# Optimization experiments

Measured on AMD Instinct MI355X. Metric: run time of the kernel, lower is better.

## Reference

```python
import math
import numpy as np
import jax
import jax.numpy as jnp
from jax import lax

D_MODEL = 1024
BATCH = 2
SEQ = 16384
DEPTH = 4

CTX_LEN = 256
GRID_W = 64
N_MIXERS = 4
GROUP_W = D_MODEL // N_MIXERS
D_FF = 4 * D_MODEL
NORM_EPS = 1e-6

S5_CH = 16
S5_GROUPS = GROUP_W // S5_CH
S5_STATE = 64
S5_DT_MIN = 1e-3
S5_DT_MAX = 1e-1

ML_HEADS = 4
ML_DH = GROUP_W // ML_HEADS
ML_CHUNK = 128
ML_CONV = 3

DA_HEADS = 4
DA_DQK = GROUP_W // (2 * DA_HEADS)
DA_DV = 2 * DA_DQK
Q_BLOCK = 128
ROPE_BASE = 10000.0

GLA_HEADS = 4
GLA_DK = GROUP_W // (2 * GLA_HEADS)
GLA_DV = GROUP_W // GLA_HEADS
GLA_RANK = 16
GLA_TAU = 16.0
GLA_CHUNK = 16

IN_WIDTHS = (
    GROUP_W,
    GROUP_W, GROUP_W, GROUP_W, GROUP_W, 4 * ML_HEADS,
    GROUP_W, GROUP_W, GROUP_W,
    GLA_HEADS * GLA_DK, GLA_HEADS * GLA_DK, GROUP_W, GROUP_W, 2 * GLA_RANK,
)
IN_DIM = sum(IN_WIDTHS)


F32 = jnp.float32


def rms_norm(x, g):
    xf = x.astype(F32)
    y = xf * lax.rsqrt(jnp.mean(xf * xf, axis=-1, keepdims=True) + NORM_EPS)
    return y * g.astype(F32)


def split_cols(z):
    idx = np.cumsum(IN_WIDTHS)[:-1].tolist()
    return jnp.split(z, idx, axis=-1)


def to_heads(t, n_heads, dh):
    return t.astype(F32).reshape(t.shape[0], t.shape[1], n_heads, dh).transpose(0, 2, 1, 3)


def merge_heads(t):
    b, h, l, d = t.shape
    return t.transpose(0, 2, 1, 3).reshape(b, l, h * d)


def rev(t, d, axis):
    return jnp.flip(t, axis=axis) if d == 1 else t


def short_conv(x, w, b):
    pad = w.shape[0] // 2
    y = lax.conv_general_dilated(x, w[:, None, :].astype(x.dtype), window_strides=(1,), padding=[(pad, pad)],
                                 dimension_numbers=('NWC', 'WIO', 'NWC'), feature_group_count=x.shape[-1])
    return y + b


def axial_rope(n_tok, dim):
    rows = n_tok // GRID_W
    row = jnp.repeat(jnp.arange(rows, dtype=F32), GRID_W)
    col = jnp.tile(jnp.arange(GRID_W, dtype=F32), rows)
    n_freq = dim // 4
    inv = ROPE_BASE ** (-jnp.arange(n_freq, dtype=F32) / n_freq)
    ang = jnp.concatenate([row[:, None] * inv, col[:, None] * inv], axis=-1)
    return jnp.cos(ang), jnp.sin(ang)


def apply_rope(x, cos, sin):
    c = cos[None, :, None, None, :]
    s = sin[None, :, None, None, :]
    x1, x2 = x[..., 0::2], x[..., 1::2]
    return jnp.stack([x1 * c - x2 * s, x1 * s + x2 * c], axis=-1).reshape(x.shape)


def s5_discretize(lam_re, lam_im, log_step, b_re, b_im):
    lam_re, lam_im = lam_re.astype(F32), lam_im.astype(F32)
    b_re, b_im = b_re.astype(F32), b_im.astype(F32)
    dt = jnp.exp(log_step.astype(F32))[:, None]
    mag = jnp.exp(lam_re * dt)
    lb_re, lb_im = mag * jnp.cos(lam_im * dt), mag * jnp.sin(lam_im * dt)
    den = lam_re * lam_re + lam_im * lam_im
    fr = ((lb_re - 1.0) * lam_re + lb_im * lam_im) / den
    fi = (lb_im * lam_re - (lb_re - 1.0) * lam_im) / den
    bb_re = fr[..., None] * b_re - fi[..., None] * b_im
    bb_im = fr[..., None] * b_im + fi[..., None] * b_re
    return lb_re, lb_im, bb_re, bb_im


def complex_linear_combine(e1, e2):
    a1r, a1i, b1r, b1i = e1
    a2r, a2i, b2r, b2i = e2
    return (a2r * a1r - a2i * a1i, a2r * a1i + a2i * a1r,
            a2r * b1r - a2i * b1i + b2r, a2r * b1i + a2i * b1r + b2i)


def s5_scan(u, lb_re, lb_im, bb_re, bb_im, h0_re, h0_im):
    bu_re = jnp.einsum('blgh,gph->blgp', u, bb_re)
    bu_im = jnp.einsum('blgh,gph->blgp', u, bb_im)
    bu_re = bu_re.at[:, 0].add(lb_re * h0_re - lb_im * h0_im)
    bu_im = bu_im.at[:, 0].add(lb_re * h0_im + lb_im * h0_re)
    a_re = jnp.broadcast_to(lb_re, bu_re.shape)
    a_im = jnp.broadcast_to(lb_im, bu_im.shape)
    _, _, h_re, h_im = lax.associative_scan(complex_linear_combine, (a_re, a_im, bu_re, bu_im), axis=1)
    return h_re, h_im


def s5_readout(h_re, h_im, c_re, c_im):
    return (jnp.einsum('blgp,ghp->blgh', h_re, c_re.astype(F32))
            - jnp.einsum('blgp,ghp->blgh', h_im, c_im.astype(F32)))


def s5_direction(u_ctx, u_lat, lam_re, lam_im, log_step, b_re, b_im, c_re, c_im, d, need_ctx):
    lb_re, lb_im, bb_re, bb_im = s5_discretize(lam_re, lam_im, log_step, b_re, b_im)
    uc, ul = rev(u_ctx, d, 1), rev(u_lat, d, 1)
    zero = jnp.zeros((uc.shape[0], S5_GROUPS, S5_STATE), F32)
    hc_re, hc_im = s5_scan(uc, lb_re, lb_im, bb_re, bb_im, zero, zero)
    hl_re, hl_im = s5_scan(ul, lb_re, lb_im, bb_re, bb_im, hc_re[:, -1], hc_im[:, -1])
    y_lat = rev(s5_readout(hl_re, hl_im, c_re, c_im), d, 1)
    y_ctx = rev(s5_readout(hc_re, hc_im, c_re, c_im), d, 1) if need_ctx else None
    return y_ctx, y_lat


def s5_mixer(u_ctx, u_lat, p, need_ctx):
    def grouped(u):
        return u.astype(F32).reshape(u.shape[0], u.shape[1], S5_GROUPS, S5_CH)
    uc, ul = grouped(u_ctx), grouped(u_lat)
    outs = [s5_direction(uc, ul, p['s5_lam_re'][d], p['s5_lam_im'][d], p['s5_log_step'][d],
                         p['s5_b_re'][d], p['s5_b_im'][d], p['s5_c_re'][d], p['s5_c_im'][d], d, need_ctx)
            for d in range(2)]
    d_skip = p['s5_d'].reshape(S5_GROUPS, S5_CH)

    def glu(y, u):
        y = (y + d_skip * u).reshape(u.shape[0], u.shape[1], GROUP_W)
        g = jax.nn.gelu(y)
        return g * jax.nn.sigmoid(g @ p['s5_glu_w'] + p['s5_glu_b'])

    y_lat = glu(outs[0][1] + outs[1][1], ul)
    y_ctx = glu(outs[0][0] + outs[1][0], uc) if need_ctx else None
    return y_ctx, y_lat


def mlstm_chunked(q, k, v, ig, lf, state, chunk, need_out):
    bsz, nh, n_tok, dh = q.shape
    nc = n_tok // chunk
    qc = q.reshape(bsz, nh, nc, chunk, dh)
    kc = k.reshape(bsz, nh, nc, chunk, dh)
    vc = v.reshape(bsz, nh, nc, chunk, dh)
    igc = ig.reshape(bsz, nh, nc, chunk)
    bcum = jnp.cumsum(lf.reshape(bsz, nh, nc, chunk), axis=-1)
    btot = bcum[..., -1]
    w = btot[..., None] - bcum + igc
    g = jnp.max(w, axis=-1)
    e = jnp.exp(w - g[..., None])
    c_chunk = jnp.einsum('bhcs,bhcsv,bhcsk->bhcvk', e, vc, kc)
    n_chunk = jnp.einsum('bhcs,bhcsk->bhck', e, kc)

    def step(carry, inp):
        c_st, n_st, m_st = carry
        bt, gt, ct, nt = inp
        m_new = jnp.maximum(bt + m_st, gt)
        a = jnp.exp(bt + m_st - m_new)
        s = jnp.exp(gt - m_new)
        c_new = a[..., None, None] * c_st + s[..., None, None] * ct
        n_new = a[..., None] * n_st + s[..., None] * nt
        return (c_new, n_new, m_new), (c_st, n_st, m_st)

    mv = lambda t: jnp.moveaxis(t, 2, 0)
    final, (c_prev, n_prev, m_prev) = lax.scan(step, state, (mv(btot), mv(g), mv(c_chunk), mv(n_chunk)))
    if not need_out:
        return None, final
    c_prev = jnp.moveaxis(c_prev, 0, 2)
    n_prev = jnp.moveaxis(n_prev, 0, 2)
    m_prev = jnp.moveaxis(m_prev, 0, 2)

    lower = jnp.tril(jnp.ones((chunk, chunk), bool))
    dmat = jnp.where(lower, bcum[..., :, None] - bcum[..., None, :] + igc[..., None, :], -jnp.inf)
    inter = bcum + m_prev[..., None]
    m_t = jnp.maximum(inter, jnp.max(dmat, axis=-1))
    sc = jnp.einsum('bhctd,bhcsd->bhcts', qc, kc) * jnp.exp(dmat - m_t[..., None])
    a_int = jnp.exp(inter - m_t)
    num = (jnp.einsum('bhcts,bhcsv->bhctv', sc, vc)
           + a_int[..., None] * jnp.einsum('bhcvk,bhctk->bhctv', c_prev, qc))
    den = jnp.sum(sc, axis=-1) + a_int * jnp.einsum('bhck,bhctk->bhct', n_prev, qc)
    h = num / jnp.maximum(jnp.abs(den), jnp.exp(-m_t))[..., None]
    return h.reshape(bsz, nh, n_tok, dh), final


def mlstm_prep(q_in, k_in, v, gates, p):
    bsz, n_tok = q_in.shape[:2]
    qk = jax.nn.silu(short_conv(jnp.concatenate([q_in, k_in], axis=-1).astype(F32), p['ml_conv_w'], p['ml_conv_b']))
    q, k = jnp.split(qk, 2, axis=-1)
    gt = (gates + p['ml_gate_b']).astype(F32).reshape(bsz, n_tok, 4, ML_HEADS).transpose(0, 2, 3, 1)
    ig = gt[:, 0::2]
    lf = jax.nn.log_sigmoid(gt[:, 1::2])
    return (to_heads(q, ML_HEADS, ML_DH), to_heads(k, ML_HEADS, ML_DH) * ML_DH ** -0.5,
            to_heads(v, ML_HEADS, ML_DH), ig, lf)


def mlstm_mixer(zc, zl, p, need_ctx):
    cq, ck, cv, cig, clf = mlstm_prep(zc[0], zc[1], zc[2], zc[4], p)
    lq, lk, lv, lig, llf = mlstm_prep(zl[0], zl[1], zl[2], zl[4], p)
    bsz = lq.shape[0]
    zero = (jnp.zeros((bsz, ML_HEADS, ML_DH, ML_DH), F32), jnp.zeros((bsz, ML_HEADS, ML_DH), F32),
            jnp.zeros((bsz, ML_HEADS), F32))
    h_lat, h_ctx = 0.0, 0.0
    for d in range(2):
        hc, st = mlstm_chunked(rev(cq, d, 2), rev(ck, d, 2), rev(cv, d, 2), rev(cig[:, d], d, 2),
                               rev(clf[:, d], d, 2), zero, ML_CHUNK, need_ctx)
        hl, _ = mlstm_chunked(rev(lq, d, 2), rev(lk, d, 2), rev(lv, d, 2), rev(lig[:, d], d, 2),
                              rev(llf[:, d], d, 2), st, ML_CHUNK, True)
        h_lat = h_lat + rev(hl, d, 2)
        if need_ctx:
            h_ctx = h_ctx + rev(hc, d, 2)
    gain = p['ml_norm_g'].reshape(ML_HEADS, 1, ML_DH)

    def finish(h, o):
        return jax.nn.sigmoid(o.astype(F32)) * merge_heads(rms_norm(h, gain))

    y_ctx = finish(h_ctx, zc[3]) if need_ctx else None
    return y_ctx, finish(h_lat, zl[3])


def diff_attention_mixer(zc, zl, p, layer_idx, need_ctx):
    def heads_qk(t):
        return t.astype(F32).reshape(t.shape[0], t.shape[1], DA_HEADS, 2, DA_DQK)

    def heads_v(t):
        return t.astype(F32).reshape(t.shape[0], t.shape[1], DA_HEADS, DA_DV)

    scale = DA_DQK ** -0.5
    bsz, n_tok = zl[0].shape[:2]
# ... rest of the reference not shown
```

## Files before the change

### kernel.hip

```cpp
#include <hip/hip_runtime.h>
#include <hip/hip_cooperative_groups.h>
#include <stdint.h>
#include <stdio.h>
namespace cg = cooperative_groups;

#ifndef MEGA
#define MEGA 1
#endif
#define PROBE 0

#define NT 256
typedef unsigned short ushort_t;
using bf16x8 = __attribute__((ext_vector_type(8))) short;
using f32x4 = __attribute__((ext_vector_type(4))) float;
using f32x16 = __attribute__((ext_vector_type(16))) float;
typedef float f2 __attribute__((ext_vector_type(2)));

constexpr int B_ = 2, SEQ = 16384, CTX = 256, TOK = SEQ + CTX, NTOK = B_ * TOK, DM = 1024, DEPTH = 4;
constexpr int IND = 2864, INDP = 2944, DFF = 4096, NCH = 130;
constexpr int MLST_SZ = 4224;
constexpr int GLST_SZ = 2112;
constexpr int SMEM_BYTES = 66 * 1024 + 16;

constexpr int ZC_S5U = 0, ZC_MLQ = 256, ZC_MLK = 512, ZC_MLV = 768, ZC_MLO = 1024, ZC_MLG = 1280;
constexpr int ZC_DAQ = 1296, ZC_DAK = 1552, ZC_DAV = 1808;
constexpr int ZC_GLQ = 2064, ZC_GLK = 2192, ZC_GLV = 2320, ZC_GLR = 2576, ZC_GLA = 2832;

struct Params {
  const float *x, *c, *ctx, *c_ctx, *ada_w, *ada_b, *norm1_g, *norm2_g, *w_in, *s5_lam_re, *s5_lam_im, *s5_log_step,
      *s5_b_re, *s5_b_im, *s5_c_re, *s5_c_im, *s5_d, *s5_glu_w, *s5_glu_b, *ml_conv_w, *ml_conv_b, *ml_gate_b,
      *ml_norm_g, *da_lam, *da_norm_g, *gla_alpha_w, *gla_alpha_b, *gla_norm_g, *w_out, *mlp_w1, *mlp_w2, *final_norm_g;
  float* out;
  float* xres;
  ushort_t* z;
  ushort_t* mix;
  ushort_t* hidden;
  ushort_t *wt_in, *wt_out, *w1t, *w2t, *glut;
  ushort_t* mlqk;
  ushort_t* s5g;
  float* mlst;
  float* mod;
  ushort_t* h;
  float* alpha;
  float* gates;
  float* s5st;
  float* glast;
  ushort_t* vt;
  unsigned* qctr;
};

__device__ __forceinline__ int ltid() { int t = threadIdx.x; asm volatile("" : "+v"(t)); return t; }
__device__ __forceinline__ int launder_s(int x) { asm volatile("" : "+s"(x)); return x; }
__device__ __forceinline__ float bf2f(ushort_t u) { return __uint_as_float(((unsigned)u) << 16); }
__device__ __forceinline__ ushort_t f2bf(float f) {
  unsigned u = __float_as_uint(f);
  u += 0x7fffu + ((u >> 16) & 1u);
  return (ushort_t)(u >> 16);
}
__device__ __forceinline__ unsigned pack2(float a, float b) {
  typedef __bf16 bf2_t __attribute__((ext_vector_type(2)));
  typedef float f2_t __attribute__((ext_vector_type(2)));
  f2_t v = {a, b};
  return __builtin_bit_cast(unsigned, __builtin_convertvector(v, bf2_t));
}
__device__ __forceinline__ float wave_sum(float v) {
#pragma unroll
  for (int o = 32; o; o >>= 1) v += __shfl_xor(v, o);
  return v;
}
__device__ __forceinline__ float sigmoidf_(float x) { return 1.f / (1.f + __expf(-x)); }
__device__ __forceinline__ float logsigmoidf_(float x) { return fminf(x, 0.f) - log1pf(__expf(-fabsf(x))); }
__device__ __forceinline__ void unpack8(uint4 v, float* f) {
  f[0] = __uint_as_float(v.x << 16); f[1] = __uint_as_float(v.x & 0xffff0000u);
  f[2] = __uint_as_float(v.y << 16); f[3] = __uint_as_float(v.y & 0xffff0000u);
  f[4] = __uint_as_float(v.z << 16); f[5] = __uint_as_float(v.z & 0xffff0000u);
  f[6] = __uint_as_float(v.w << 16); f[7] = __uint_as_float(v.w & 0xffff0000u);
}
__device__ __forceinline__ int dir_chunk(int d, int c) { return d == 0 ? c : (c < 2 ? 1 - c : 131 - c); }

__device__ void phase_init(const Params& P, int bid, int nblk, char* smem) {
  const int tid = ltid();
  if (bid == 0 && tid < 2 * DEPTH) P.qctr[tid] = 0u;
  size_t total4 = (size_t)NTOK * 256;
  for (size_t i = (size_t)bid * NT + tid; i < total4; i += (size_t)nblk * NT) {
    int r = (int)(i >> 8), c4 = (int)(i & 255);
    int b = r / TOK, t = r % TOK;
    const float4* src = (t < CTX) ? (const float4*)(P.ctx + ((size_t)(b * CTX + t)) * DM)
                                  : (const float4*)(P.x + ((size_t)(b * SEQ + t - CTX)) * DM);
    ((float4*)P.xres)[i] = src[c4];
  }
  float* sv = (float*)smem;
  float* red = sv + 3072;
  for (int i = tid; i < 3072; i += NT) {
    int row = i >> 10, k = i & 1023;
    float v = (row < 2) ? P.c[row * DM + k] : P.c_ctx[k];
    sv[i] = v / (1.f + expf(-v));
  }
  __syncthreads();
  for (int item = bid; item < 4 * 96; item += nblk) {
    int l = item / 96, cgp = item % 96;
    int jj = tid & 63, kq = tid >> 6;
    int col = cgp * 64 + jj;
    const float* w = P.ada_w + (size_t)l * DM * 6144 + col;
    float a0 = 0, a1 = 0, a2 = 0;
    for (int k = kq * 256; k < kq * 256 + 256; ++k) {
      float wv = w[(size_t)k * 6144];
      a0 += sv[k] * wv; a1 += sv[1024 + k] * wv; a2 += sv[2048 + k] * wv;
    }
    red[(kq * 3 + 0) * 64 + jj] = a0; red[(kq * 3 + 1) * 64 + jj] = a1; red[(kq * 3 + 2) * 64 + jj] = a2;
    __syncthreads();
    if (tid < 192) {
      int row = tid >> 6;
      float s = red[(0 * 3 + row) * 64 + jj] + red[(1 * 3 + row) * 64 + jj] + red[(2 * 3 + row) * 64 + jj] +
                red[(3 * 3 + row) * 64 + jj] + P.ada_b[l * 6144 + col];
      P.mod[(l * 3 + row) * 6144 + col] = s;
    }
    __syncthreads();
  }
}

__device__ void conv_tile(const float* __restrict__ W, int Nsrc, int K, ushort_t* Wt, int kt, int nt, int Nvalid, float* tile) {
  const int tid = ltid();
#pragma unroll
  for (int p = 0; p < 4; ++p) {
    int kk = p * 16 + (tid >> 4), nn = (tid & 15) * 4;
    int n = nt * 64 + nn;
    float4 v = make_float4(0, 0, 0, 0);
    if (n < Nvalid) v = *(const float4*)(W + (size_t)(kt * 64 + kk) * Nsrc + n);
    tile[kk * 65 + nn + 0] = v.x; tile[kk * 65 + nn + 1] = v.y; tile[kk * 65 + nn + 2] = v.z; tile[kk * 65 + nn + 3] = v.w;
  }
  __syncthreads();
#pragma unroll
  for (int p = 0; p < 4; ++p) {
    int nn = p * 16 + (tid >> 4), kk = (tid & 15) * 4;
    uint2 o;
    o.x = pack2(tile[(kk + 0) * 65 + nn], tile[(kk + 1) * 65 + nn]);
    o.y = pack2(tile[(kk + 2) * 65 + nn], tile[(kk + 3) * 65 + nn]);
    *(uint2*)(Wt + (size_t)(nt * 64 + nn) * K + kt * 64 + kk) = o;
  }
  __syncthreads();
}
__device__ void phase_convw(const Params& P, int l, int bid, int nblk, char* smem) {
  float* tile = (float*)smem;
  const int n0 = 16 * 46, n1 = n0 + 256, n2 = n1 + 1024, n3 = n2 + 1024, n4 = n3 + 16;
  for (int it = bid; it < n4; it += nblk) {
    if (it < n0) conv_tile(P.w_in + (size_t)l * DM * IND, IND, DM, P.wt_in, it / 46, it % 46, IND, tile);
    else if (it < n1) { int i = it - n0; conv_tile(P.w_out + (size_t)l * DM * DM, DM, DM, P.wt_out, i / 16, i % 16, DM, tile); }
    else if (it < n2) { int i = it - n1; conv_tile(P.mlp_w1 + (size_t)l * DM * DFF, DFF, DM, P.w1t, i / 64, i % 64, DFF, tile); }
    else if (it < n3) { int i = it - n2; conv_tile(P.mlp_w2 + (size_t)l * DFF * DM, DM, DFF, P.w2t, i / 16, i % 16, DM, tile); }
    else { int i = it - n3; conv_tile(P.s5_glu_w + (size_t)l * 256 * 256, 256, 256, P.glut, i / 4, i % 4, 256, tile); }
  }
}

__device__ void phase_norm(const Params& P, int l, int which, int bid, int nblk) {
  const int wid = ltid() >> 6, lane = ltid() & 63;
  const float* g = (which == 0 ? P.norm1_g : P.norm2_g) + l * DM;
  const int shoff = which == 0 ? 0 : 3072, scoff = shoff + 1024;
  for (int r = bid * 4 + wid; r < NTOK; r += nblk * 4) {
    int b = r / TOK, t = r % TOK;
    int mrow = (t < CTX) ? 2 : b;
    const float* md = P.mod + (l * 3 + mrow) * 6144;
    const float4* xr = (const float4*)(P.xres + (size_t)r * DM);
    float4 v[4];
    float ss = 0;
#pragma unroll
    for (int i = 0; i < 4; ++i) {
      v[i] = xr[lane + 64 * i];
      ss += v[i].x * v[i].x + v[i].y * v[i].y + v[i].z * v[i].z + v[i].w * v[i].w;
    }
    ss = wave_sum(ss);
    float rstd = rsqrtf(ss * (1.f / DM) + 1e-6f);
#pragma unroll
    for (int i = 0; i < 4; ++i) {
      int col = (lane + 64 * i) * 4;
      float4 gg = *(const float4*)(g + col);
      float4 sc = *(const float4*)(md + scoff + col);
      float4 sh = *(const float4*)(md + shoff + col);
      float y0 = v[i].x * rstd * gg.x * (1.f + sc.x) + sh.x;
      float y1 = v[i].y * rstd * gg.y * (1.f + sc.y) + sh.y;
      float y2 = v[i].z * rstd * gg.z * (1.f + sc.z) + sh.z;
      float y3 = v[i].w * rstd * gg.w * (1.f + sc.w) + sh.w;
      uint2 o; o.x = pack2(y0, y1); o.y = pack2(y2, y3);
      *(uint2*)(P.h + (size_t)r * DM + col) = o;
    }
  }
}

enum { G_ZIN = 0, G_GLU = 1, G_WOUT = 2, G_W1 = 3, G_W2 = 4 };
template <int MODE>
__device__ void gemm_phase(const Params& P, int l, const ushort_t* A, const ushort_t* Bt, int K, int ntn, int bid, int nblk, char* smem) {
  ushort_t* As = (ushort_t*)smem;
  ushort_t* Bs = As + 128 * 72;
  const int tid = ltid(), wid = tid >> 6, lane = tid & 63, fr = lane & 15, fq = lane >> 4, wr = wid >> 1, wc = wid & 1;
  const int ntiles = (NTOK / 128) * ntn;
  const int nk = K / 64;
  for (int tile = bid; tile < ntiles; tile += nblk) {
    const int mt = tile / ntn, nt = tile % ntn;
    const int row0 = mt * 128, col0 = nt * 128;
    f32x4 acc[4][4];
#pragma unroll
    for (int m = 0; m < 4; ++m)
#pragma unroll
      for (int n = 0; n < 4; ++n) acc[m][n] = f32x4{0.f, 0.f, 0.f, 0.f};
    const ushort_t* Ag = A + (size_t)row0 * K;
    const ushort_t* Bg = Bt + (size_t)col0 * K;
    const int lrr = tid >> 3, lck = tid & 7;
    const ushort_t* Ap = Ag + (size_t)lrr * K + lck * 8;
    const ushort_t* Bp = Bg + (size_t)lrr * K + lck * 8;
    const size_t rs32 = (size_t)32 * K;
    uint4 ra0 = *(const uint4*)(Ap), ra1 = *(const uint4*)(Ap + rs32), ra2 = *(const uint4*)(Ap + 2 * rs32), ra3 = *(const uint4*)(Ap + 3 * rs32);
    uint4 rb0 = *(const uint4*)(Bp), rb1 = *(const uint4*)(Bp + rs32), rb2 = *(const uint4*)(Bp + 2 * rs32), rb3 = *(const uint4*)(Bp + 3 * rs32);
    ushort_t* Asw = As + lrr * 72 + lck * 8;
    ushort_t* Bsw = Bs + lrr * 72 + lck * 8;
    for (int kt = 0; kt < nk; ++kt) {
      *(uint4*)(Asw) = ra0; *(uint4*)(Asw + 32 * 72) = ra1; *(uint4*)(Asw + 64 * 72) = ra2; *(uint4*)(Asw + 96 * 72) = ra3;
      *(uint4*)(Bsw) = rb0; *(uint4*)(Bsw + 32 * 72) = rb1; *(uint4*)(Bsw + 64 * 72) = rb2; *(uint4*)(Bsw + 96 * 72) = rb3;
      __syncthreads();
      if (kt + 1 < nk) {
        const int ko = (kt + 1) * 64;
        ra0 = *(const uint4*)(Ap + ko); ra1 = *(const uint4*)(Ap + rs32 + ko); ra2 = *(const uint4*)(Ap + 2 * rs32 + ko); ra3 = *(const uint4*)(Ap + 3 * rs32 + ko);
        rb0 = *(const uint4*)(Bp + ko); rb1 = *(const uint4*)(Bp + rs32 + ko); rb2 = *(const uint4*)(Bp + 2 * rs32 + ko); rb3 = *(const uint4*)(Bp + 3 * rs32 + ko);
      }
#pragma unroll
      for (int ks = 0; ks < 2; ++ks) {
        bf16x8 a[4], b[4];
#pragma unroll
        for (int m = 0; m < 4; ++m) a[m] = *(const bf16x8*)(As + (wr * 64 + m * 16 + fr) * 72 + ks * 32 + fq * 8);
#pragma unroll
        for (int n = 0; n < 4; ++n) b[n] = *(const bf16x8*)(Bs + (wc * 64 + n * 16 + fr) * 72 + ks * 32 + fq * 8);
#pragma unroll
        for (int m = 0; m < 4; ++m)
#pragma unroll
          for (int n = 0; n < 4; ++n) acc[m][n] = __builtin_amdgcn_mfma_f32_16x16x32_bf16(a[m], b[n], acc[m][n], 0, 0, 0);
      }
      __syncthreads();
    }
#pragma unroll
    for (int m = 0; m < 4; ++m) {
#pragma unroll
      for (int j = 0; j < 4; ++j) {
        const int row = row0 + wr * 64 + m * 16 + fq * 4 + j;
        int mrow = 0;
        if (MODE == G_WOUT || MODE == G_W2) { int b = row / TOK, t = row % TOK; mrow = (t < CTX) ? 2 : b; }
#pragma unroll
        for (int n = 0; n < 4; ++n) {
          const int col = col0 + wc * 64 + n * 16 + fr;
          const float v = acc[m][n][j];
          if (MODE == G_ZIN) {
            if (col < IND) {
              P.z[(size_t)row * IND + col] = f2bf(v);
              if (col >= ZC_MLG && col < ZC_MLG + 16) P.gates[(size_t)row * 48 + col - ZC_MLG] = v;
              else if (col >= ZC_GLA) P.gates[(size_t)row * 48 + 16 + col - ZC_GLA] = v;
            }
          } else if (MODE == G_GLU) {
            float g = bf2f(P.s5g[(size_t)row * 256 + col]);
            float val = v + P.s5_glu_b[l * 256 + col];
            P.mix[(size_t)row * DM + col] = f2bf(g * sigmoidf_(val));
          } else if (MODE == G_WOUT) {
            float gate = P.mod[(l * 3 + mrow) * 6144 + 2048 + col];
            P.xres[(size_t)row * DM + col] += gate * v;
          } else if (MODE == G_W1) {
            float rl = fmaxf(v, 0.f);
            P.hidden[(size_t)row * DFF + col] = f2bf(rl * rl);
          } else {
            float gate = P.mod[(l * 3 + mrow) * 6144 + 5120 + col];
            P.xres[(size_t)row * DM + col] += gate * v;
          }
        }
      }
    }
  }
}

__device__ void phase_prep(const Params& P, int l, int bid, int nblk) {
  const size_t gtid = (size_t)bid * NT + ltid(), gstride = (size_t)nblk * NT;
  for (size_t idx = gtid; idx < (size_t)NTOK * 64; idx += gstride) {
    const int r = (int)(idx >> 6), c = (int)(idx & 63) * 8;
    const int t = r % TOK;
    const float* cw = P.ml_conv_w + (size_t)l * 3 * 512 + c;
    const float* cb = P.ml_conv_b + l * 512 + c;
    float x0[8], xm[8], xp[8];
    unpack8(*(const uint4*)(P.z + (size_t)r * IND + ZC_MLQ + c), x0);
    const bool hp = (t != 0 && t != CTX), hn = (t != CTX - 1 && t != TOK - 1);
    if (hp) unpack8(*(const uint4*)(P.z + (size_t)(r - 1) * IND + ZC_MLQ + c), xm);
    if (hn) unpack8(*(const uint4*)(P.z + (size_t)(r + 1) * IND + ZC_MLQ + c), xp);
    float o[8];
    const float sc = (c >= 256) ? 0.125f : 1.f;
#pragma unroll
    for (int e = 0; e < 8; ++e) {
      float y = cw[512 + e] * x0[e] + cb[e];
      if (hp) y += cw[e] * xm[e];
      if (hn) y += cw[1024 + e] * xp[e];
      o[e] = y * sigmoidf_(y) * sc;
    }
    *(uint4*)(P.mlqk + (size_t)r * 512 + c) = make_uint4(pack2(o[0], o[1]), pack2(o[2], o[3]), pack2(o[4], o[5]), pack2(o[6], o[7]));
  }
  for (size_t idx = gtid; idx < (size_t)NTOK * 64; idx += gstride) {
    const int r = (int)(idx >> 6), dk = (int)(idx & 63) * 4;
    const int d = dk >> 7, kk = dk & 127;
    const float* W = P.gla_alpha_w + ((size_t)(l * 2 + d) * 16) * 128 + kk;
    const float4* a4 = (const float4*)(P.gates + (size_t)r * 48 + 16 + d * 16);
    float4 v = *(const float4*)(P.gla_alpha_b + (l * 2 + d) * 128 + kk);
#pragma unroll
    for (int q = 0; q < 4; ++q) {
      const float4 a = a4[q];
      const float av[4] = {a.x, a.y, a.z, a.w};
#pragma unroll
      for (int e = 0; e < 4; ++e) {
        const float4 w = *(const float4*)(W + (q * 4 + e) * 128);
        v.x += av[e] * w.x; v.y += av[e] * w.y; v.z += av[e] * w.z; v.w += av[e] * w.w;
      }
    }
    float4 o;
    o.x = __expf(logsigmoidf_(v.x) * (1.f / 16.f)); o.y = __expf(logsigmoidf_(v.y) * (1.f / 16.f));
    o.z = __expf(logsigmoidf_(v.z) * (1.f / 16.f)); o.w = __expf(logsigmoidf_(v.w) * (1.f / 16.f));
    *(float4*)(P.alpha + (size_t)r * 256 + dk) = o;
  }
  const float qscale = 0.17677669529663687f;
  for (size_t idx = gtid; idx < (size_t)NTOK * 64; idx += gstride) {
    const int r = (int)(idx >> 6), rem = (int)(idx & 63);
    const int which = rem >> 5, hm = (rem >> 2) & 7, quad = rem & 3;
    const int t = r % TOK;
    uint4* p = (uint4*)(P.z + (size_t)r * IND + (which ? ZC_DAK : ZC_DAQ) + hm * 32 + quad * 8);
    float x[8];
    unpack8(*p, x);
    if (t >= CTX) {
      const int tl = t - CTX;
      const float posv = (quad < 2) ? (float)(tl >> 6) : (float)(tl & 63);
      const int f0 = (quad & 1) * 4;
#pragma unroll
      for (int e = 0; e < 4; ++e) {
        const int f = f0 + e;
        const float inv = f == 0 ? 1.f : f == 1 ? 0.31622776601683794f : f == 2 ? 0.1f : f == 3 ? 0.031622776601683794f
                        : f == 4 ? 0.01f : f == 5 ? 0.0031622776601683794f : f == 6 ? 0.001f : 0.00031622776601683794f;
        const float ang = posv * inv;
        const float cs = cosf(ang), sn = sinf(ang);
        const float x1 = x[2 * e], x2 = x[2 * e + 1];
        x[2 * e] = x1 * cs - x2 * sn;
        x[2 * e + 1] = x1 * sn + x2 * cs;
      }
    }
    if (!which) {
#pragma unroll
      for (int e = 0; e < 8; ++e) x[e] *= qscale;
    }
    *p = make_uint4(pack2(x[0], x[1]), pack2(x[2], x[3]), pack2(x[4], x[5]), pack2(x[6], x[7]));
  }
}

struct S5Par { float lbr, lbi; f2 bb[16]; };
__device__ __forceinline__ void s5_params(const Params& P, int l, int d, int g, int p, S5Par& q) {
// ... 357 lines not shown
    for (int k = 0; k < 16; ++k) S[k] = f2{0.f, 0.f};
    float ap = 1.f;
    for (int sb = 0; sb < 8; ++sb) {
      __syncthreads();
      gl_stage(P, b, h, d, j, sb, lane, ks, qs, as, vs, false);
      __syncthreads();
      for (int ti = 0; ti < 16; ++ti) {
        const float vv = vs[ti * 64 + lane];
        const f2 v2 = {vv, vv};
        const float4* k4 = (const float4*)(ks + ti * 32);
        const float4* a4 = (const float4*)(as + ti * 32);
#pragma unroll
        for (int k = 0; k < 8; ++k) {
          float4 kv = k4[k], av = a4[k];
          S[2 * k] = f2{av.x, av.y} * S[2 * k] + f2{kv.x, kv.y} * v2;
          S[2 * k + 1] = f2{av.z, av.w} * S[2 * k + 1] + f2{kv.z, kv.w} * v2;
        }
        ap *= as[ti * 32 + (lane & 31)];
      }
    }
    float* st = P.glast + (size_t)item * GLST_SZ;
#pragma unroll
    for (int k = 0; k < 16; ++k) { st[(2 * k) * 64 + lane] = S[k].x; st[(2 * k + 1) * 64 + lane] = S[k].y; }
    if (lane < 32) st[2048 + lane] = ap;
  }
}
__device__ void phase_gl_p2(const Params& P, int bid, int nblk) {
  const int wid = ltid() >> 6, lane = ltid() & 63;
  for (int it = ((bid + nblk - 260 % nblk) % nblk) * 4 + wid; it < 16 * 32; it += nblk * 4) {
    int bhd = it / 32, slab = it % 32;
    int e = slab * 64 + lane;
    float st = 0.f;
    float* base = P.glast + (size_t)bhd * NCH * GLST_SZ;
    for (int c0 = 0; c0 < NCH; c0 += 10) {
      float x[10], A[10];
#pragma unroll
      for (int i = 0; i < 10; ++i) {
        const float* pc = base + (size_t)(c0 + i) * GLST_SZ;
        x[i] = pc[e]; A[i] = pc[2048 + slab];
      }
#pragma unroll
      for (int i = 0; i < 10; ++i) {
        float* pc = base + (size_t)(c0 + i) * GLST_SZ;
        pc[e] = st;
        st = A[i] * st + x[i];
      }
    }
  }
}
__device__ void unit_gl_p3(const Params& P, int unit, char* smem) {
  const int wid = ltid() >> 6, lane = ltid() & 63;
  float* ks = (float*)smem + wid * GL_WAVE_LDS;
  float* qs = ks + 512; float* as = qs + 512; float* vs = as + 512;
  {
    int item = unit * 4 + wid;
    int c = item % NCH, d = (item / NCH) % 2, h = (item / (NCH * 2)) % 4, b = item / (NCH * 8);
    int j = dir_chunk(d, c);
    const float* st = P.glast + (size_t)item * GLST_SZ;
    f2 S[16];
#pragma unroll
    for (int k = 0; k < 16; ++k) S[k] = f2{st[(2 * k) * 64 + lane], st[(2 * k + 1) * 64 + lane]};
    ushort_t* outp = d == 0 ? (P.mix + 768 + h * 64 + lane) : (P.z + ZC_MLK + h * 64 + lane);
    const size_t ostride = d == 0 ? DM : IND;
    for (int sb = 0; sb < 8; ++sb) {
      __syncthreads();
      gl_stage(P, b, h, d, j, sb, lane, ks, qs, as, vs, true);
      __syncthreads();
      for (int ti = 0; ti < 16; ++ti) {
        const float vv = vs[ti * 64 + lane];
        const f2 v2 = {vv, vv};
        const float4* k4 = (const float4*)(ks + ti * 32);
        const float4* a4 = (const float4*)(as + ti * 32);
        const float4* q4 = (const float4*)(qs + ti * 32);
        f2 oa = {0.f, 0.f}, ob = {0.f, 0.f};
#pragma unroll
        for (int k = 0; k < 8; ++k) {
          float4 kv = k4[k], av = a4[k], qv = q4[k];
          S[2 * k] = f2{av.x, av.y} * S[2 * k] + f2{kv.x, kv.y} * v2;
          S[2 * k + 1] = f2{av.z, av.w} * S[2 * k + 1] + f2{kv.z, kv.w} * v2;
          oa += f2{qv.x, qv.y} * S[2 * k];
          ob += f2{qv.z, qv.w} * S[2 * k + 1];
        }
        int sl = sb * 16 + ti;
        int nl = d == 0 ? sl : 127 - sl;
        size_t r = (size_t)(b * TOK + j * 128 + nl);
        outp[r * ostride] = f2bf((oa.x + oa.y) + (ob.x + ob.y));
      }
    }
  }
}
__device__ void phase_finish(const Params& P, int l, int bid, int nblk) {
  const int wid = ltid() >> 6, lane = ltid() & 63;
  for (int it = bid * 4 + wid; it < NTOK * 2; it += nblk * 4) {
    const int r = it >> 1, which = it & 1;
    const int ch = lane * 4;
    ushort_t* mp = P.mix + (size_t)r * DM + (which ? 768 : 256) + ch;
    const ushort_t* zp = P.z + (size_t)r * IND + (which ? ZC_MLK : ZC_MLQ) + ch;
    uint2 a = *(const uint2*)mp, bb = *(const uint2*)zp;
    float v[4];
    v[0] = __uint_as_float(a.x << 16) + __uint_as_float(bb.x << 16);
    v[1] = __uint_as_float(a.x & 0xffff0000u) + __uint_as_float(bb.x & 0xffff0000u);
    v[2] = __uint_as_float(a.y << 16) + __uint_as_float(bb.y << 16);
    v[3] = __uint_as_float(a.y & 0xffff0000u) + __uint_as_float(bb.y & 0xffff0000u);
    float ss = v[0] * v[0] + v[1] * v[1] + v[2] * v[2] + v[3] * v[3];
    ss += __shfl_xor(ss, 1); ss += __shfl_xor(ss, 2); ss += __shfl_xor(ss, 4); ss += __shfl_xor(ss, 8);
    float rstd = rsqrtf(ss * (1.f / 64.f) + 1e-6f);
    uint2 gz = *(const uint2*)(P.z + (size_t)r * IND + (which ? ZC_GLR : ZC_MLO) + ch);
    float gt[4] = {__uint_as_float(gz.x << 16), __uint_as_float(gz.x & 0xffff0000u), __uint_as_float(gz.y << 16),
                   __uint_as_float(gz.y & 0xffff0000u)};
    float o[4];
#pragma unroll
    for (int i = 0; i < 4; ++i) {
      if (which == 0) {
        float gain = P.ml_norm_g[l * 256 + ch + i];
        o[i] = sigmoidf_(gt[i]) * (v[i] * rstd * gain);
      } else {
        float gain = P.gla_norm_g[l * 64 + ((ch + i) & 63)];
        o[i] = (v[i] * rstd * gain) * (gt[i] * sigmoidf_(gt[i]));
      }
    }
    uint2 ov; ov.x = pack2(o[0], o[1]); ov.y = pack2(o[2], o[3]);
    *(uint2*)mp = ov;
  }
}

__device__ void phase_vt(const Params& P, int bid, int nblk, char* smem) {
  ushort_t* tile = (ushort_t*)smem;
  const int tid = ltid();
  const int nitems = B_ * 4 * (TOK / 64);
  for (int it = bid; it < nitems; it += nblk) {
    const int tb = it % 260, head = (it / 260) % 4, b = it / 1040;
    __syncthreads();
#pragma unroll
    for (int i = 0; i < 2; ++i) {
      int id = tid + 256 * i, tok = id >> 3, vc = id & 7;
      uint4 v = *(const uint4*)(P.z + (size_t)(b * TOK + tb * 64 + tok) * IND + ZC_DAV + head * 64 + vc * 8);
      unsigned* d = (unsigned*)(tile + tok * 66 + vc * 8);
      d[0] = v.x; d[1] = v.y; d[2] = v.z; d[3] = v.w;
    }
    __syncthreads();
#pragma unroll
    for (int i = 0; i < 2; ++i) {
      int id = tid + 256 * i, v = id >> 3, tc = id & 7;
      unsigned w[4];
#pragma unroll
      for (int e = 0; e < 4; ++e)
        w[e] = (unsigned)tile[(tc * 8 + 2 * e) * 66 + v] | ((unsigned)tile[(tc * 8 + 2 * e + 1) * 66 + v] << 16);
      *(uint4*)(P.vt + (size_t)((b * 4 + head) * 64 + v) * TOK + tb * 64 + tc * 8) = make_uint4(w[0], w[1], w[2], w[3]);
    }
  }
}

__device__ void phase_attn(const Params& P, int l, int bid, int nblk, char* smem) {
  ushort_t* Ks = (ushort_t*)smem;
  ushort_t* Vt = Ks + 64 * 72;
  const int tid = ltid(), wid = tid >> 6, lane = tid & 63, r = lane & 31, h = lane >> 5;
  const float lam_init = 0.8f - 0.6f * expf(-0.3f * (float)l);
  float lam;
  {
    const float* lp = P.da_lam + l * 128;
    float s01 = 0.f, s23 = 0.f;
    for (int i = 0; i < 32; ++i) { s01 += lp[i] * lp[32 + i]; s23 += lp[64 + i] * lp[96 + i]; }
    lam = expf(s01) - expf(s23) + lam_init;
  }
  const float LOG2E = 1.4426950408889634f;
  const int nitems = 1024 + 16;
  const int srow = tid >> 3, sck = tid & 7;
  for (int item = bid; item < nitems; item += nblk) {
    int b, head, q0, nkeys;
    if (item < 1024) { int qb = item % 128; head = (item / 128) % 4; b = item / 512; q0 = CTX + qb * 128; nkeys = TOK; }
    else { int i2 = item - 1024; int qb = i2 % 2; head = (i2 / 2) % 4; b = i2 / 8; q0 = qb * 128; nkeys = CTX; }
    const size_t qrow = (size_t)(b * TOK + q0 + wid * 32 + r);
    bf16x8 Qf[2][2];
#pragma unroll
    for (int mp = 0; mp < 2; ++mp)
#pragma unroll
      for (int s = 0; s < 2; ++s) Qf[mp][s] = *(const bf16x8*)(P.z + qrow * IND + ZC_DAQ + head * 64 + mp * 32 + 16 * s + 8 * h);
    f32x16 O[2][2];
#pragma unroll
    for (int mp = 0; mp < 2; ++mp)
#pragma unroll
      for (int mt = 0; mt < 2; ++mt)
#pragma unroll
        for (int i = 0; i < 16; ++i) O[mp][mt][i] = 0.f;
    float m[2] = {-INFINITY, -INFINITY}, lsum[2] = {0.f, 0.f};
    const ushort_t* kbase = P.z + (size_t)(b * TOK) * IND + ZC_DAK + head * 64 + (size_t)srow * IND + sck * 8;
    const ushort_t* vbase = P.vt + (size_t)((b * 4 + head) * 64 + srow) * TOK + sck * 8;
    uint4 rk0 = *(const uint4*)(kbase), rk1 = *(const uint4*)(kbase + (size_t)32 * IND);
    uint4 rv0 = *(const uint4*)(vbase), rv1 = *(const uint4*)(vbase + (size_t)32 * TOK);
    const int ntile = nkeys / 64;
    for (int kt = 0; kt < ntile; ++kt) {
      __syncthreads();
      *(uint4*)(Ks + srow * 72 + sck * 8) = rk0; *(uint4*)(Ks + (srow + 32) * 72 + sck * 8) = rk1;
      *(uint4*)(Vt + srow * 72 + sck * 8) = rv0; *(uint4*)(Vt + (srow + 32) * 72 + sck * 8) = rv1;
      __syncthreads();
      if (kt + 1 < ntile) {
        const ushort_t* kp = kbase + (size_t)((kt + 1) * 64) * IND;
        const ushort_t* vp = vbase + (kt + 1) * 64;
        rk0 = *(const uint4*)(kp); rk1 = *(const uint4*)(kp + (size_t)32 * IND);
        rv0 = *(const uint4*)(vp); rv1 = *(const uint4*)(vp + (size_t)32 * TOK);
      }
#pragma unroll
      for (int kb = 0; kb < 2; ++kb) {
        bf16x8 Pf[2][2];
#pragma unroll
        for (int mp = 0; mp < 2; ++mp) {
          f32x16 S;
#pragma unroll
          for (int i = 0; i < 16; ++i) S[i] = 0.f;
#pragma unroll
          for (int s = 0; s < 2; ++s) {
            bf16x8 a = *(const bf16x8*)(Ks + (kb * 32 + r) * 72 + mp * 32 + 16 * s + 8 * h);
            S = __builtin_amdgcn_mfma_f32_32x32x16_bf16(a, Qf[mp][s], S, 0, 0, 0);
          }
          float mx = S[0];
#pragma unroll
          for (int i = 1; i < 16; ++i) mx = fmaxf(mx, S[i]);
          mx = fmaxf(mx, __shfl_xor(mx, 32)) * LOG2E;
          if (__any(mx > m[mp])) {
            float mn = fmaxf(m[mp], mx);
            float al = __builtin_amdgcn_exp2f(m[mp] - mn);
            m[mp] = mn;
            lsum[mp] *= al;
#pragma unroll
            for (int i = 0; i < 16; ++i) { O[mp][0][i] *= al; O[mp][1][i] *= al; }
          }
          float p[16];
          float ps = 0.f;
#pragma unroll
          for (int i = 0; i < 16; ++i) { p[i] = __builtin_amdgcn_exp2f(fmaf(S[i], LOG2E, -m[mp])); ps += p[i]; }
          lsum[mp] += ps;
#pragma unroll
          for (int s = 0; s < 2; ++s) {
            uint4 w;
            w.x = pack2(p[8 * s + 0], p[8 * s + 1]); w.y = pack2(p[8 * s + 2], p[8 * s + 3]);
            w.z = pack2(p[8 * s + 4], p[8 * s + 5]); w.w = pack2(p[8 * s + 6], p[8 * s + 7]);
            Pf[mp][s] = __builtin_bit_cast(bf16x8, w);
          }
        }
#pragma unroll
        for (int mt = 0; mt < 2; ++mt) {
#pragma unroll
          for (int s = 0; s < 2; ++s) {
            const ushort_t* vp = Vt + (mt * 32 + r) * 72 + kb * 32 + 16 * s + 4 * h;
            uint2 lo = *(const uint2*)(vp), hi = *(const uint2*)(vp + 8);
            bf16x8 a = __builtin_bit_cast(bf16x8, make_uint4(lo.x, lo.y, hi.x, hi.y));
            O[0][mt] = __builtin_amdgcn_mfma_f32_32x32x16_bf16(a, Pf[0][s], O[0][mt], 0, 0, 0);
            O[1][mt] = __builtin_amdgcn_mfma_f32_32x32x16_bf16(a, Pf[1][s], O[1][mt], 0, 0, 0);
          }
        }
      }
    }
    const float l0 = lsum[0] + __shfl_xor(lsum[0], 32), l1 = lsum[1] + __shfl_xor(lsum[1], 32);
    const float i0 = 1.f / l0, i1 = lam / l1;
    float ss = 0.f;
#pragma unroll
    for (int mt = 0; mt < 2; ++mt)
#pragma unroll
      for (int i = 0; i < 16; ++i) {
        float v = O[0][mt][i] * i0 - O[1][mt][i] * i1;
        O[0][mt][i] = v;
        ss += v * v;
      }
    ss += __shfl_xor(ss, 32);
    const float rstd = rsqrtf(ss * (1.f / 64.f) + 1e-6f) * (1.f - lam_init);
    ushort_t* op = P.mix + qrow * DM + 512 + head * 64;
#pragma unroll
    for (int mt = 0; mt < 2; ++mt)
#pragma unroll
      for (int g = 0; g < 4; ++g) {
        const int v0 = mt * 32 + 8 * g + 4 * h;
        const float4 gn = *(const float4*)(P.da_norm_g + l * 64 + v0);
        uint2 o;
        o.x = pack2(O[0][mt][4 * g + 0] * rstd * gn.x, O[0][mt][4 * g + 1] * rstd * gn.y);
        o.y = pack2(O[0][mt][4 * g + 2] * rstd * gn.z, O[0][mt][4 * g + 3] * rstd * gn.w);
        *(uint2*)(op + v0) = o;
      }
  }
}

__device__ void phase_final(const Params& P, int bid, int nblk) {
  const int wid = ltid() >> 6, lane = ltid() & 63;
  for (int q = bid * 4 + wid; q < B_ * SEQ; q += nblk * 4) {
    int b = q / SEQ, tl = q % SEQ;
    const float4* xr = (const float4*)(P.xres + (size_t)(b * TOK + CTX + tl) * DM);
    float4 v[4];
    float ss = 0;
#pragma unroll
    for (int i = 0; i < 4; ++i) {
      v[i] = xr[lane + 64 * i];
      ss += v[i].x * v[i].x + v[i].y * v[i].y + v[i].z * v[i].z + v[i].w * v[i].w;
    }
    ss = wave_sum(ss);
    float rstd = rsqrtf(ss * (1.f / DM) + 1e-6f);
    float4* o = (float4*)(P.out + (size_t)q * DM);
#pragma unroll
    for (int i = 0; i < 4; ++i) {
      float4 gg = ((const float4*)P.final_norm_g)[lane + 64 * i];
      o[lane + 64 * i] = make_float4(v[i].x * rstd * gg.x, v[i].y * rstd * gg.y, v[i].z * rstd * gg.z, v[i].w * rstd * gg.w);
    }
  }
}

constexpr int NPH = 11;
__device__ __forceinline__ int next_unit(unsigned* ctr, char* smem) {
  int* sh = (int*)(smem + SMEM_BYTES - 16);
  __syncthreads();
  if (ltid() == 0) *sh = (int)atomicAdd(ctr, 1u);
  __syncthreads();
  return *sh;
}
__device__ __forceinline__ void run_phase(const Params& P, int l, int ph, int bid, int nblk, char* smem) {
  bid = launder_s(bid); nblk = launder_s(nblk); l = launder_s(l);
  switch (ph) {
    case 0: phase_convw(P, l, bid, nblk, smem); phase_norm(P, l, 0, bid, nblk); break;
    case 1: gemm_phase<G_ZIN>(P, l, P.h, P.wt_in, DM, INDP / 128, bid, nblk, smem); break;
    case 2: phase_vt(P, bid, nblk, smem); phase_prep(P, l, bid, nblk); break;
    case 3:
      for (;;) {
        const int u = next_unit(P.qctr + l * 2, smem);
        if (u >= 520 + 520 + 2080) break;
        if (u < 520) unit_ml_p1(P, l, u, smem);
        else if (u < 1040) unit_gl_p1(P, u - 520, smem);
        else unit_s5_p1(P, l, u - 1040, smem);
      }
      break;
    case 4: phase_s5_p2(P, l, bid, nblk); phase_ml_p2(P, bid, nblk); phase_gl_p2(P, bid, nblk); __syncthreads();
            phase_attn(P, l, bid, nblk, smem); break;
    case 5:
      for (;;) {
        const int u = next_unit(P.qctr + l * 2 + 1, smem);
        if (u >= 520 + 520 + 1040) break;
        if (u < 520) unit_ml_p3(P, l, u, smem);
        else if (u < 1040) unit_gl_p3(P, u - 520, smem);
        else unit_s5_p3(P, l, u - 1040, smem);
      }
      break;
    case 6: phase_finish(P, l, bid, nblk); __syncthreads(); gemm_phase<G_GLU>(P, l, P.s5g, P.glut, 256, 2, bid, nblk, smem); break;
    case 7: gemm_phase<G_WOUT>(P, l, P.mix, P.wt_out, DM, 8, bid, nblk, smem); break;
    case 8: phase_norm(P, l, 1, bid, nblk); break;
    case 9: gemm_phase<G_W1>(P, l, P.h, P.w1t, DM, 32, bid, nblk, smem); break;
    case 10: gemm_phase<G_W2>(P, l, P.hidden, P.w2t, DFF, 8, bid, nblk, smem); break;
  }
}

#if MEGA
__global__ void __launch_bounds__(NT, 2) k_mega(Params P) {
  __shared__ __attribute__((aligned(16))) char smem[SMEM_BYTES];
  cg::grid_group grid = cg::this_grid();
  const int bid = blockIdx.x, nblk = gridDim.x;
  phase_init(P, bid, nblk, smem);
  grid.sync();
  for (int l = 0; l < DEPTH; ++l) {
    for (int ph = 0; ph < NPH; ++ph) {
      run_phase(P, l, ph, bid, nblk, smem);
      grid.sync();
#if PROBE == 1
      if (ph == 4) { phase_attn(P, l, bid, nblk, smem); grid.sync(); }
#elif PROBE == 2
      if (ph == 1 || ph == 9) { run_phase(P, l, ph, bid, nblk, smem); grid.sync(); }
#elif PROBE == 3
      if (ph == 3 || ph == 5) { run_phase(P, l, ph, bid, nblk, smem); grid.sync(); }
#endif
    }
  }
  phase_final(P, bid, nblk);
}
#else
__global__ void __launch_bounds__(NT, 2) k_init(Params P) {
  __shared__ __attribute__((aligned(16))) char smem[SMEM_BYTES];
  phase_init(P, blockIdx.x, gridDim.x, smem);
}
template <int PH>
__global__ void __launch_bounds__(NT, 2) k_phase(Params P, int l) {
  __shared__ __attribute__((aligned(16))) char smem[SMEM_BYTES];
  run_phase(P, l, PH, blockIdx.x, gridDim.x, smem);
}
__global__ void __launch_bounds__(NT, 2) k_final(Params P) { phase_final(P, blockIdx.x, gridDim.x); }
#endif

extern "C" void kernel_launch(void* const* d_in, const int* in_sizes, int n_in, void* d_out, int out_size, void* d_ws,
                              size_t ws_size, hipStream_t stream) {
  Params P{};
  const float** pp = (const float**)&P;
  for (int i = 0; i < 32; ++i) pp[i] = (const float*)d_in[i];
  P.out = (float*)d_out;
  char* w = (char*)d_ws;
  size_t off = 0;
  auto take = [&](size_t bytes) { char* p = w + off; off += (bytes + 255) & ~(size_t)255; return p; };
  P.xres = (float*)take((size_t)NTOK * DM * 4);
  char* R = take((size_t)NTOK * DFF * 2);
  P.z = (ushort_t*)R;
  P.mix = (ushort_t*)(R + (size_t)NTOK * IND * 2);
  P.hidden = (ushort_t*)R;
  P.wt_in = (ushort_t*)take((size_t)INDP * DM * 2);
  P.wt_out = (ushort_t*)take((size_t)DM * DM * 2);
  P.w1t = (ushort_t*)take((size_t)DFF * DM * 2);
  P.w2t = (ushort_t*)take((size_t)DM * DFF * 2);
  P.glut = (ushort_t*)take((size_t)256 * 256 * 2);
  P.mlqk = (ushort_t*)take((size_t)NTOK * 512 * 2);
  P.s5g = (ushort_t*)take((size_t)NTOK * 256 * 2);
  P.mlst = (float*)take((size_t)B_ * 4 * 2 * NCH * MLST_SZ * 4);
  P.mod = (float*)take((size_t)DEPTH * 3 * 6144 * 4);
  P.qctr = (unsigned*)take(256);
  if (off > ws_size) { fprintf(stderr, "ws too small: need %zu have %zu\n", off, ws_size); return; }
  char* o = (char*)d_out;
  size_t ooff = 0;
  auto otake = [&](size_t bytes) { char* p = o + ooff; ooff += (bytes + 255) & ~(size_t)255; return p; };
  P.h = (ushort_t*)otake((size_t)NTOK * DM * 2);
  {
    char* hb = (char*)P.h;
    size_t ho = 0;
    auto htake = [&](size_t bytes) { char* p = hb + ho; ho += (bytes + 255) & ~(size_t)255; return p; };
    P.alpha = (float*)htake((size_t)NTOK * 256 * 4);
    P.s5st = (float*)htake((size_t)B_ * 2 * 16 * NCH * 128 * 4);
    P.glast = (float*)htake((size_t)B_ * 4 * 2 * NCH * GLST_SZ * 4);
    if (ho > (size_t)NTOK * DM * 2) { fprintf(stderr, "alias overflow\n"); return; }
  }
  P.gates = (float*)otake((size_t)NTOK * 48 * 4);
  P.vt = (ushort_t*)otake((size_t)B_ * 4 * 64 * TOK * 2);
  if (ooff > (size_t)out_size * 4) { fprintf(stderr, "out scratch too small\n"); return; }

#if MEGA
  static int grid_blocks = 0;
  if (!grid_blocks) {
    int dev = 0, cus = 0, per_cu = 0;
    hipGetDevice(&dev);
    hipDeviceGetAttribute(&cus, hipDeviceAttributeMultiprocessorCount, dev);
    hipOccupancyMaxActiveBlocksPerMultiprocessor(&per_cu, k_mega, NT, 0);
    if (per_cu > 2) per_cu = 2;
    grid_blocks = cus * per_cu;
  }
  void* args[] = {&P};
  hipError_t e = hipLaunchCooperativeKernel((void*)k_mega, dim3(grid_blocks), dim3(NT), args, 0, stream);
  if (e != hipSuccess) fprintf(stderr, "cooperative launch failed: %s (grid %d)\n", hipGetErrorString(e), grid_blocks);
#else
  const int G = 512;
  k_init<<<G, NT, 0, stream>>>(P);
  for (int l = 0; l < DEPTH; ++l) {
    k_phase<0><<<G, NT, 0, stream>>>(P, l);
    k_phase<1><<<G, NT, 0, stream>>>(P, l);
    k_phase<2><<<G, NT, 0, stream>>>(P, l);
    k_phase<3><<<G, NT, 0, stream>>>(P, l);
    k_phase<4><<<G, NT, 0, stream>>>(P, l);
    k_phase<5><<<G, NT, 0, stream>>>(P, l);
    k_phase<6><<<G, NT, 0, stream>>>(P, l);
    k_phase<7><<<G, NT, 0, stream>>>(P, l);
    k_phase<8><<<G, NT, 0, stream>>>(P, l);
    k_phase<9><<<G, NT, 0, stream>>>(P, l);
    k_phase<10><<<G, NT, 0, stream>>>(P, l);
  }
  k_final<<<G, NT, 0, stream>>>(P);
#endif
}
```

Before: 18.05 ms.

## Replace cooperative grid.sync with hierarchical per-XCD atomic barrier in megakernel

```diff
diff --git a/kernel.hip b/kernel.hip
--- a/kernel.hip
+++ b/kernel.hip
@@ -20,7 +20,7 @@
 constexpr int IND = 2864, INDP = 2944, DFF = 4096, NCH = 130;
 constexpr int MLST_SZ = 4224;
 constexpr int GLST_SZ = 2112;
-constexpr int SMEM_BYTES = 66 * 1024 + 16;
+constexpr int SMEM_BYTES = 66 * 1024 + 32;
 
 constexpr int ZC_S5U = 0, ZC_MLQ = 256, ZC_MLK = 512, ZC_MLV = 768, ZC_MLO = 1024, ZC_MLG = 1280;
 constexpr int ZC_DAQ = 1296, ZC_DAK = 1552, ZC_DAV = 1808;
@@ -47,6 +47,7 @@
   float* glast;
   ushort_t* vt;
   unsigned* qctr;
+  unsigned* xbar;
 };
 
 __device__ __forceinline__ int ltid() { int t = threadIdx.x; asm volatile("" : "+v"(t)); return t; }
@@ -1010,6 +1011,69 @@
   }
 }
 
+
+#define XB_TMO      128
+#define XB_XCNT(j)  (256  + 64 * (j))
+#define XB_XSUB(j)  (1280 + 64 * (j))
+#define XB_XGEN(j)  (2304 + 64 * (j))
+#define XB_TOP      3328
+#define XB_TOPGEN   3392
+#define XCD_BAR_WORDS 3456
+#define XB_SPIN_CAP (1u << 20)
+#define LAS __attribute__((address_space(3)))
+__device__ __forceinline__ unsigned xb_ld(unsigned* p)              { return __hip_atomic_load(p, __ATOMIC_RELAXED, __HIP_MEMORY_SCOPE_AGENT); }
+__device__ __forceinline__ unsigned xb_add(unsigned* p, unsigned v) { return __hip_atomic_fetch_add(p, v, __ATOMIC_RELAXED, __HIP_MEMORY_SCOPE_AGENT); }
+__device__ __forceinline__ unsigned xb_xcc_id() { return (unsigned)__builtin_amdgcn_s_getreg((3 << 11) | 20) & 0xFu; }
+#define XB_SPIN(cond, bar) do { unsigned _sp = 0; while (cond) { __builtin_amdgcn_s_sleep(1); \
+    if ((++_sp & 255u) == 0u) { if (xb_ld(&(bar)[XB_TMO])) break; if (_sp > XB_SPIN_CAP) { atomicAdd(&(bar)[XB_TMO], 1u); break; } } } } while (0)
+struct XcdBarrier { unsigned* bar; unsigned x; volatile LAS unsigned* st; };
+__device__ __forceinline__ XcdBarrier xcd_barrier_post(unsigned* bar, volatile LAS unsigned* st) {
+  XcdBarrier b; b.bar = bar; b.x = xb_xcc_id(); b.st = st;
+  if (threadIdx.x == 0) (void)xb_add(&bar[XB_XCNT(b.x)], 1u);
+  return b;
+}
+__device__ __forceinline__ void xcd_barrier_complete(unsigned* bar, unsigned x, unsigned& nloc, unsigned& nx) {
+  const unsigned G = gridDim.x * gridDim.y * gridDim.z;
+  unsigned sum, cnt, mine, sp = 0u;
+  for (;;) {
+    sum = 0u; cnt = 0u; mine = 0u;
+#pragma unroll
+    for (unsigned j = 0; j < 16; ++j) { const unsigned c = xb_ld(&bar[XB_XCNT(j)]); sum += c; cnt += (c > 0u) ? 1u : 0u; mine = (j == x) ? c : mine; }
+    if (sum == G) break;
+    __builtin_amdgcn_s_sleep(1);
+    if ((++sp & 255u) == 0u) { if (xb_ld(&bar[XB_TMO])) break; if (sp > XB_SPIN_CAP) { atomicAdd(&bar[XB_TMO], 1u); break; } }
+  }
+  nloc = mine > 0u ? mine : 1u; nx = cnt > 0u ? cnt : 1u;
+}
+__device__ __forceinline__ void xcd_barrier(const XcdBarrier& b) {
+  asm volatile("s_waitcnt vmcnt(0)" ::: "memory");
+  __syncthreads();
+  if (threadIdx.x == 0) {
+    unsigned* bar = b.bar;
+    __builtin_amdgcn_s_waitcnt(0);
+    unsigned nloc = b.st[0], nx = b.st[1];
+    if (nloc == 0u) { xcd_barrier_complete(bar, b.x, nloc, nx); b.st[0] = nloc; b.st[1] = nx; }
+    const unsigned old = xb_add(&bar[XB_XSUB(b.x)], 1u);
+    const unsigned gen = old / nloc;
+    if (old + 1u == (gen + 1u) * nloc) {
+      __builtin_amdgcn_fence(__ATOMIC_RELEASE, "agent");
+      asm volatile("s_waitcnt vmcnt(0)" ::: "memory");
+      const unsigned og = xb_add(&bar[XB_TOP], 1u);
+      const unsigned tg = og / nx;
+      if (og + 1u == (tg + 1u) * nx) xb_add(&bar[XB_TOPGEN], 1u);
+      else XB_SPIN(xb_ld(&bar[XB_TOPGEN]) == tg, bar);
+      __builtin_amdgcn_fence(__ATOMIC_ACQUIRE, "agent");
+      xb_add(&bar[XB_XGEN(b.x)], 1u);
+      asm volatile("s_waitcnt vmcnt(0)" ::: "memory");
+    } else {
+      XB_SPIN(xb_ld(&bar[XB_XGEN(b.x)]) == gen, bar);
+      __builtin_amdgcn_fence(__ATOMIC_ACQUIRE, "agent");
+      asm volatile("s_waitcnt vmcnt(0)" ::: "memory");
+    }
+  }
+  __syncthreads();
+}
+
 constexpr int NPH = 11;
 __device__ __forceinline__ int next_unit(unsigned* ctr, char* smem) {
   int* sh = (int*)(smem + SMEM_BYTES - 16);
@@ -1057,18 +1121,24 @@
   __shared__ __attribute__((aligned(16))) char smem[SMEM_BYTES];
   cg::grid_group grid = cg::this_grid();
   const int bid = blockIdx.x, nblk = gridDim.x;
+  volatile LAS unsigned* st = (volatile LAS unsigned*)(smem + SMEM_BYTES - 32);
+  if (threadIdx.x == 0) { st[0] = 0u; st[1] = 0u; }
+  for (int i = bid * NT + threadIdx.x; i < XCD_BAR_WORDS; i += nblk * NT) P.xbar[i] = 0u;
   phase_init(P, bid, nblk, smem);
   grid.sync();
+  XcdBarrier xb = xcd_barrier_post(P.xbar, st);
   for (int l = 0; l < DEPTH; ++l) {
     for (int ph = 0; ph < NPH; ++ph) {
       run_phase(P, l, ph, bid, nblk, smem);
-      grid.sync();
+      xcd_barrier(xb);
 #if PROBE == 1
-      if (ph == 4) { phase_attn(P, l, bid, nblk, smem); grid.sync(); }
+      if (ph == 4) { phase_attn(P, l, bid, nblk, smem); xcd_barrier(xb); }
 #elif PROBE == 2
-      if (ph == 1 || ph == 9) { run_phase(P, l, ph, bid, nblk, smem); grid.sync(); }
-#elif PROBE == 3
-      if (ph == 3 || ph == 5) { run_phase(P, l, ph, bid, nblk, smem); grid.sync(); }
+      if (ph == 1 || ph == 9) { run_phase(P, l, ph, bid, nblk, smem); xcd_barrier(xb); }
+#elif PROBE == 4
+      if (ph == 0) { for (int q = 0; q < 10; ++q) xcd_barrier(xb); }
+#elif PROBE == 5
+      if (ph == 0 || ph == 8) { run_phase(P, l, ph, bid, nblk, smem); xcd_barrier(xb); }
 #endif
     }
   }
@@ -1111,6 +1181,7 @@
   P.mlst = (float*)take((size_t)B_ * 4 * 2 * NCH * MLST_SZ * 4);
   P.mod = (float*)take((size_t)DEPTH * 3 * 6144 * 4);
   P.qctr = (unsigned*)take(256);
+  P.xbar = (unsigned*)take((size_t)XCD_BAR_WORDS * 4);
   if (off > ws_size) { fprintf(stderr, "ws too small: need %zu have %zu\n", off, ws_size); return; }
   char* o = (char*)d_out;
   size_t ooff = 0;
```

Measured after the change: 16.51 ms. 8.5% less time.
